# Kernel optimization log

Hardware: AMD Instinct MI355X
Metric: run time of the kernel (lower is better)

The kernel has to match this reference:

```python
"""Hybrid decoder layer: post-norm DeepNorm macaron block whose token-mixing sub-layer runs two parallel branches
(sliding-window GQA with attention sinks, and a Mamba-2 SSD mixer) on the same normalised input, merged Griffin-style by
per-channel sigmoid gates, then one output projection.

Inputs : x (BATCH, SEQ, D_MODEL) float32 plus per-layer parameters stacked along a leading DEPTH axis.
Output : (BATCH, SEQ, D_MODEL).
"""
import math
import jax, jax.numpy as jnp
from jax import lax

D_MODEL = 1024
BATCH = 2
SEQ = 8192
DEPTH = 1

N_Q_HEADS = 16
N_KV_HEADS = 4
HEAD_DIM = 64
WINDOW = 128
ATTN_BLOCK = 128
ATTN_Q = N_Q_HEADS * HEAD_DIM
ATTN_KV = N_KV_HEADS * HEAD_DIM
SSM_EXPAND = 2
D_INNER = SSM_EXPAND * D_MODEL
SSM_HEAD_DIM = 64
N_SSM_HEADS = D_INNER // SSM_HEAD_DIM
N_SSM_GROUPS = 4
HEADS_PER_GROUP = N_SSM_HEADS // N_SSM_GROUPS
D_STATE = 128
CONV_WIDTH = 4
CHUNK = 128
CONV_DIM = D_INNER + 2 * N_SSM_GROUPS * D_STATE
OFF_Q = 0
OFF_K = OFF_Q + ATTN_Q
OFF_V = OFF_K + ATTN_KV
OFF_Z = OFF_V + ATTN_KV
OFF_XBC = OFF_Z + D_INNER
OFF_DT = OFF_XBC + CONV_DIM
OFF_GA = OFF_DT + N_SSM_HEADS
OFF_GS = OFF_GA + D_MODEL
D_IN_PROJ = OFF_GS + D_MODEL
D_FF = 2816
FFN_RES_WEIGHT = 0.5
LN_EPS = 1e-5
RMS_EPS = 1e-5
DEEPNORM_ALPHA = (2.0 * DEPTH) ** 0.25
DEEPNORM_BETA = (8.0 * DEPTH) ** -0.25


def layer_norm(x, g, b):
    xf = x.astype(jnp.float32)
    mu = jnp.mean(xf, axis=-1, keepdims=True)
    var = jnp.mean(jnp.square(xf - mu), axis=-1, keepdims=True)
    y = (xf - mu) * lax.rsqrt(var + LN_EPS)
    return (y * g.astype(jnp.float32) + b.astype(jnp.float32)).astype(x.dtype)


def swiglu(x, w_gate, w_up, w_down):
    return (jax.nn.silu(x @ w_gate) * (x @ w_up)) @ w_down


def causal_depthwise_conv(u, w, b):
    y = lax.conv_general_dilated(u, w[:, None, :], window_strides=(1,), padding=[(CONV_WIDTH - 1, 0)],
                                 dimension_numbers=("NWC", "WIO", "NWC"), feature_group_count=u.shape[-1])
    return y + b


def sliding_window_sink_attention(q, k, v, sinks):
    b, s = q.shape[0], q.shape[1]
    nb = s // ATTN_BLOCK
    rep = N_Q_HEADS // N_KV_HEADS
    qb = q.reshape(b, nb, ATTN_BLOCK, N_KV_HEADS, rep, HEAD_DIM)
    kb = k.reshape(b, nb, ATTN_BLOCK, N_KV_HEADS, HEAD_DIM)
    vb = v.reshape(b, nb, ATTN_BLOCK, N_KV_HEADS, HEAD_DIM)

    def with_prev(t):
        prev = jnp.pad(t, ((0, 0), (1, 0), (0, 0), (0, 0), (0, 0)))[:, :-1]
        return jnp.concatenate([prev, t], axis=2)

    kk, vv = with_prev(kb), with_prev(vb)
    scores = jnp.einsum("bnqgrd,bnkgd->bngrqk", qb, kk).astype(jnp.float32) * (HEAD_DIM ** -0.5)
    qi = jnp.arange(ATTN_BLOCK)[:, None] + ATTN_BLOCK
    kj = jnp.arange(2 * ATTN_BLOCK)[None, :]
    diff = qi - kj
    band = (diff >= 0) & (diff < WINDOW)
    in_cur = jnp.arange(2 * ATTN_BLOCK) >= ATTN_BLOCK
    mask = band[None] & ((jnp.arange(nb)[:, None, None] > 0) | in_cur[None, None, :])
    scores = jnp.where(mask[None, :, None, None], scores, -jnp.inf)
    sink = sinks.astype(jnp.float32).reshape(N_KV_HEADS, rep)[None, None, :, :, None, None]
    sink = jnp.broadcast_to(sink, scores.shape[:-1] + (1,))
    probs = jax.nn.softmax(jnp.concatenate([scores, sink], axis=-1), axis=-1)[..., :-1]
    out = jnp.einsum("bngrqk,bnkgd->bnqgrd", probs.astype(v.dtype), vv)
    return out.reshape(b, s, ATTN_Q)


def segsum_exp(a):
    t = a.shape[-1]
    rep = jnp.broadcast_to(a[..., None], a.shape + (t,))
    strict = jnp.tril(jnp.ones((t, t), dtype=bool), -1)
    cs = jnp.cumsum(jnp.where(strict, rep, 0.0), axis=-2)
    incl = jnp.tril(jnp.ones((t, t), dtype=bool), 0)
    return jnp.exp(jnp.where(incl, cs, -jnp.inf))


def ssd_chunked(x, dt, A, B, C):
    b, L = x.shape[0], x.shape[1]
    nc = L // CHUNK
    G, K, P, N = N_SSM_GROUPS, HEADS_PER_GROUP, SSM_HEAD_DIM, D_STATE
    xdt = (x * dt[..., None]).reshape(b, nc, CHUNK, G, K, P)
    dA = (dt * A).reshape(b, nc, CHUNK, G, K).transpose(0, 1, 3, 4, 2)
    Bc = B.reshape(b, nc, CHUNK, G, N)
    Cc = C.reshape(b, nc, CHUNK, G, N)
    A_cum = jnp.cumsum(dA, axis=-1)
    Lmat = segsum_exp(dA)
    CB = jnp.einsum("bclgn,bcsgn->bcgls", Cc, Bc)
    y_diag = jnp.einsum("bcgls,bcgkls,bcsgkp->bclgkp", CB, Lmat, xdt)
    decay_states = jnp.exp(A_cum[..., -1:] - A_cum)
    states = jnp.einsum("bclgn,bcgkl,bclgkp->bcgkpn", Bc, decay_states, xdt)
    chunk_decay = jnp.exp(A_cum[..., -1])

    def step(h, inp):
        s_c, d_c = inp
        return d_c[..., None, None] * h + s_c, h

    h0 = jnp.zeros((b, G, K, P, N), dtype=x.dtype)
    _, prev = lax.scan(step, h0, (jnp.moveaxis(states, 1, 0), jnp.moveaxis(chunk_decay, 1, 0)))
    prev = jnp.moveaxis(prev, 0, 1)
    y_off = jnp.einsum("bclgn,bcgkpn,bcgkl->bclgkp", Cc, prev, jnp.exp(A_cum))
    return (y_diag + y_off).reshape(b, L, G, K, P)


def ssd_branch(z, xbc, dt_raw, conv_w, conv_b, dt_bias, a_log, d_skip, norm_w):
    b, L = z.shape[0], z.shape[1]
    xbc = jax.nn.silu(causal_depthwise_conv(xbc, conv_w, conv_b))
    xs = xbc[..., :D_INNER]
    Bs = xbc[..., D_INNER:D_INNER + N_SSM_GROUPS * D_STATE].reshape(b, L, N_SSM_GROUPS, D_STATE)
    Cs = xbc[..., D_INNER + N_SSM_GROUPS * D_STATE:].reshape(b, L, N_SSM_GROUPS, D_STATE)
    xh = xs.astype(jnp.float32).reshape(b, L, N_SSM_GROUPS, HEADS_PER_GROUP, SSM_HEAD_DIM)
    dt = jax.nn.softplus(dt_raw.astype(jnp.float32) + dt_bias.astype(jnp.float32))
    dt = dt.reshape(b, L, N_SSM_GROUPS, HEADS_PER_GROUP)
    A = -jnp.exp(a_log.astype(jnp.float32)).reshape(N_SSM_GROUPS, HEADS_PER_GROUP)
    y = ssd_chunked(xh, dt, A, Bs.astype(jnp.float32), Cs.astype(jnp.float32))
    y = y + d_skip.astype(jnp.float32).reshape(N_SSM_GROUPS, HEADS_PER_GROUP)[..., None] * xh
    u = (y.reshape(b, L, D_INNER) * jax.nn.silu(z.astype(jnp.float32))).reshape(b, L, N_SSM_GROUPS, -1)
    u = u * lax.rsqrt(jnp.mean(jnp.square(u), axis=-1, keepdims=True) + RMS_EPS)
    u = u.reshape(b, L, D_INNER) * norm_w.astype(jnp.float32)
    return u.astype(z.dtype)


def hybrid_mixer(h, w_in, conv_w, conv_b, dt_bias, a_log, d_skip, ssm_norm_w, sinks, w_attn_branch, w_ssm_branch, w_out):
    b, s = h.shape[0], h.shape[1]
    proj = h @ w_in
    q = proj[..., OFF_Q:OFF_K].reshape(b, s, N_Q_HEADS, HEAD_DIM)
    k = proj[..., OFF_K:OFF_V].reshape(b, s, N_KV_HEADS, HEAD_DIM)
    v = proj[..., OFF_V:OFF_Z].reshape(b, s, N_KV_HEADS, HEAD_DIM)
    z = proj[..., OFF_Z:OFF_XBC]
    xbc = proj[..., OFF_XBC:OFF_DT]
    dt_raw = proj[..., OFF_DT:OFF_GA]
    gate_attn = jax.nn.sigmoid(proj[..., OFF_GA:OFF_GS])
    gate_ssm = jax.nn.sigmoid(proj[..., OFF_GS:])
    y_attn = sliding_window_sink_attention(q, k, v, sinks) @ w_attn_branch
    y_ssm = ssd_branch(z, xbc, dt_raw, conv_w, conv_b, dt_bias, a_log, d_skip, ssm_norm_w) @ w_ssm_branch
    merged = gate_attn * y_attn + gate_ssm * y_ssm
    return merged @ w_out


def _normal(k, shape, scale):
    return jax.random.normal(k, shape, jnp.float32) * scale


def setup_inputs(seed: int = 0) -> dict:
    key = jax.random.key(seed)
    ks = jax.random.split(key, 32)
    ffn_in = D_MODEL ** -0.5
    ffn_out = (D_FF ** -0.5) * DEEPNORM_BETA
    u = jax.random.uniform(ks[10], (DEPTH, N_SSM_HEADS), jnp.float32)
    dt0 = jnp.exp(u * (math.log(0.1) - math.log(0.001)) + math.log(0.001))
    dt_bias = dt0 + jnp.log(-jnp.expm1(-dt0))
    return {
        "x": jax.random.normal(ks[0], (BATCH, SEQ, D_MODEL), jnp.float32),
        "ffn1_w_gate": _normal(ks[1], (DEPTH, D_MODEL, D_FF), ffn_in),
        "ffn1_w_up": _normal(ks[2], (DEPTH, D_MODEL, D_FF), ffn_in),
        "ffn1_w_down": _normal(ks[3], (DEPTH, D_FF, D_MODEL), ffn_out),
        "ln1_g": 1.0 + _normal(ks[4], (DEPTH, D_MODEL), 0.02),
        "ln1_b": _normal(ks[5], (DEPTH, D_MODEL), 0.02),
        "w_in": _normal(ks[6], (DEPTH, D_MODEL, D_IN_PROJ), D_MODEL ** -0.5),
        "conv_w": _normal(ks[7], (DEPTH, CONV_WIDTH, CONV_DIM), CONV_WIDTH ** -0.5),
        "conv_b": _normal(ks[8], (DEPTH, CONV_DIM), 0.02),
        "dt_bias": dt_bias,
        "a_log": jnp.log(jax.random.uniform(ks[11], (DEPTH, N_SSM_HEADS), jnp.float32, 1.0, 16.0)),
        "d_skip": 1.0 + _normal(ks[12], (DEPTH, N_SSM_HEADS), 0.02),
        "ssm_norm_w": 1.0 + _normal(ks[13], (DEPTH, D_INNER), 0.02),
        "sinks": _normal(ks[14], (DEPTH, N_Q_HEADS), 0.5),
        "w_attn_branch": _normal(ks[15], (DEPTH, ATTN_Q, D_MODEL), ATTN_Q ** -0.5),
        "w_ssm_branch": _normal(ks[16], (DEPTH, D_INNER, D_MODEL), D_INNER ** -0.5),
        "w_out": _normal(ks[17], (DEPTH, D_MODEL, D_MODEL), (D_MODEL ** -0.5) * DEEPNORM_BETA),
        "ln2_g": 1.0 + _normal(ks[18], (DEPTH, D_MODEL), 0.02),
        "ln2_b": _normal(ks[19], (DEPTH, D_MODEL), 0.02),
        "ffn2_w_gate": _normal(ks[20], (DEPTH, D_MODEL, D_FF), ffn_in),
        "ffn2_w_up": _normal(ks[21], (DEPTH, D_MODEL, D_FF), ffn_in),
        "ffn2_w_down": _normal(ks[22], (DEPTH, D_FF, D_MODEL), ffn_out),
        "ln3_g": 1.0 + _normal(ks[23], (DEPTH, D_MODEL), 0.02),
        "ln3_b": _normal(ks[24], (DEPTH, D_MODEL), 0.02),
    }


def reference(x, ffn1_w_gate, ffn1_w_up, ffn1_w_down, ln1_g, ln1_b, w_in, conv_w, conv_b, dt_bias, a_log, d_skip,
              ssm_norm_w, sinks, w_attn_branch, w_ssm_branch, w_out, ln2_g, ln2_b, ffn2_w_gate, ffn2_w_up,
              ffn2_w_down, ln3_g, ln3_b):
    for i in range(DEPTH):
        x = layer_norm(DEEPNORM_ALPHA * x + FFN_RES_WEIGHT * swiglu(x, ffn1_w_gate[i], ffn1_w_up[i], ffn1_w_down[i]),
                       ln1_g[i], ln1_b[i])
        mix = hybrid_mixer(x, w_in[i], conv_w[i], conv_b[i], dt_bias[i], a_log[i], d_skip[i], ssm_norm_w[i],
                           sinks[i], w_attn_branch[i], w_ssm_branch[i], w_out[i])
        x = layer_norm(DEEPNORM_ALPHA * x + mix, ln2_g[i], ln2_b[i])
        x = layer_norm(DEEPNORM_ALPHA * x + FFN_RES_WEIGHT * swiglu(x, ffn2_w_gate[i], ffn2_w_up[i], ffn2_w_down[i]),
                       ln3_g[i], ln3_b[i])
    return x
```

## Files before the change

kernel.hip:

```cpp
#include <hip/hip_runtime.h>
#include <hip/hip_cooperative_groups.h>
#include <cstdio>
#include <cstdint>
namespace cg = cooperative_groups;
namespace pg8 {
#define PG8_LAS __attribute__((address_space(3)))
typedef unsigned short bf16_t;
typedef short bf16x8 __attribute__((ext_vector_type(8)));
typedef float f32x4 __attribute__((ext_vector_type(4)));
typedef unsigned u32x4 __attribute__((ext_vector_type(4)));
constexpr int BM = 256, BK = 64, HALF = 128, HTB = HALF * BK * 2  , STAGE_BYTES = 8 * HTB, NXCD = 8, WGM = 8;

__host__ __device__ __forceinline__ int lds_byte(int r, int c) { const int st = (r >> 4) * 2 + (c >> 5), rr = r & 15, cc = c & 31, ob = rr * 64 + cc * 2; return st * 1024 + (ob ^ (((ob >> 9) & 1) << 5)); }
__host__ __device__ __forceinline__ void stage_rc(int b, int& R, int& C) { const int st = b / 1024, sb = b % 1024, swz = sb ^ (((sb >> 9) & 1) << 5); R = (st >> 1) * 16 + swz / 64; C = (st & 1) * 32 + (swz % 64) / 2; }
__host__ __device__ __forceinline__ int perm32(int rho) { const int n = rho >> 4, i = rho & 15; return 8 * (i >> 2) + 4 * n + (i & 3); }

struct Unit { int pm, pn; };
struct Gemm { const bf16_t* A; const bf16_t* Bt; int M, N, K, lda; };

struct StaticOrder {
    int nM, nN, nwg, G, c;
    __host__ __device__ void init(int M, int N, int G_, int c_) { nM = M / BM; nN = N / BM; nwg = nM * nN; G = G_; c = c_; }
    __host__ __device__ bool next(int i, Unit& u) const {
        const long L = (long)i * G + c; if (L >= nwg) return false;
// ... 287 lines not shown
        const float rstd = 1.f / sqrtf(wave_sum(s2) * (1.f / 1024.f) + LN_EPS);
#pragma unroll
        for (int j = 0; j < 4; ++j) { const f32x4 y = v[j] * rstd * gv[j] + bv[j];
            if (dstf) *((f32x4*)(dstf + (size_t)m * 1024) + lane + 64 * j) = y;
            if (dstb) { u32x2 w; w.x = cvtpk(y.x, y.y); w.y = cvtpk(y.z, y.w); *((u32x2*)(dstb + (size_t)m * 1024) + lane + 64 * j) = w; } }
    }
}
struct ConvW { f32x4 w[4][2]; f32x4 b[2]; };
__device__ __forceinline__ void conv_load_w(ConvW& cw, const float* conv_w, const float* conv_b, int xch) {
#pragma unroll
    for (int j = 0; j < 4; ++j) { cw.w[j][0] = *(const f32x4*)(conv_w + j * 3072 + xch); cw.w[j][1] = *(const f32x4*)(conv_w + j * 3072 + xch + 4); }
    cw.b[0] = *(const f32x4*)(conv_b + xch); cw.b[1] = *(const f32x4*)(conv_b + xch + 4);
}
__device__ __forceinline__ void conv8(const bf16* P, int row, int xch, const ConvW& cw, float (&o)[8]) {
    f32x4 a0 = cw.b[0], a1 = cw.b[1];
#pragma unroll
    for (int j = 0; j < 4; ++j) { const int r = row - 3 + j;
        if (r >= 0) { const u32x4 v = *(const u32x4*)(P + (size_t)r * LDP + PC_XBC + xch);
            a0[0] += cw.w[j][0][0] * bflo(v.x); a0[1] += cw.w[j][0][1] * bfhi(v.x); a0[2] += cw.w[j][0][2] * bflo(v.y); a0[3] += cw.w[j][0][3] * bfhi(v.y);
            a1[0] += cw.w[j][1][0] * bflo(v.z); a1[1] += cw.w[j][1][1] * bfhi(v.z); a1[2] += cw.w[j][1][2] * bflo(v.w); a1[3] += cw.w[j][1][3] * bfhi(v.w); } }
#pragma unroll
    for (int i = 0; i < 4; ++i) { o[i] = siluf_(a0[i]); o[4 + i] = siluf_(a1[i]); }
}
__device__ __forceinline__ void chunk_decay(const float* dtbuf, int row0, int head, float bias, float Aneg, int lane, float& dt0, float& dt1, float& ac0, float& ac1) {
    float r0 = dtbuf[(size_t)(row0 + 2 * lane) * 32 + head] + bias, r1 = dtbuf[(size_t)(row0 + 2 * lane + 1) * 32 + head] + bias;
    dt0 = fmaxf(r0, 0.f) + log1pf(__expf(-fabsf(r0))); dt1 = fmaxf(r1, 0.f) + log1pf(__expf(-fabsf(r1)));
    const float a0 = dt0 * Aneg, a1 = dt1 * Aneg;
    float s = a0 + a1;
#pragma unroll
    for (int o = 1; o < 64; o <<= 1) { const float t = __shfl_up(s, o); if (lane >= o) s += t; }
    ac1 = s; ac0 = s - a1;
}

#define XB_TMO      128
#define XB_XCNT(j)  (256  + 64 * (j))
#define XB_XSUB(j)  (1280 + 64 * (j))
#define XB_XGEN(j)  (2304 + 64 * (j))
#define XB_TOP      3328
#define XB_TOPGEN   3392
#define XCD_BAR_WORDS 3456
#define XB_SPIN_CAP (1u << 18)

__device__ __forceinline__ unsigned xb_ld(unsigned* p)              { return __hip_atomic_load(p, __ATOMIC_RELAXED, __HIP_MEMORY_SCOPE_AGENT); }
__device__ __forceinline__ unsigned xb_add(unsigned* p, unsigned v) { return __hip_atomic_fetch_add(p, v, __ATOMIC_RELAXED, __HIP_MEMORY_SCOPE_AGENT); }
__device__ __forceinline__ unsigned xb_xcc_id() { return (unsigned)__builtin_amdgcn_s_getreg((3 << 11) | 20) & 0xFu; }
#define XB_SPIN(cond, bar) do { unsigned _sp = 0; while (cond) { __builtin_amdgcn_s_sleep(1); \
// ... 104 lines not shown
    for (int dt = 0; dt < 4; ++dt) o[dt] = (f32x4){0.f, 0.f, 0.f, 0.f};
#pragma unroll
    for (int ks = 0; ks < 5; ++ks) { const bf16x8 pf = *(const LAS bf16x8*)(lds + AT_PS + w * 5376 + fr * 336 + (32 * ks + 8 * kg) * 2);
#pragma unroll
        for (int dt = 0; dt < 4; ++dt) { const bf16x8 vf = *(const LAS bf16x8*)(lds + AT_VT + (16 * dt + fr) * 560 + (16 * w + 32 * ks + 8 * kg) * 2); o[dt] = MFMA16(vf, pf, o[dt]); } }
    bf16* orow = P + (size_t)(row0 + 16 * w + fr) * LDP + PC_Q + h * 64 + 4 * kg;
#pragma unroll
    for (int dt = 0; dt < 4; ++dt) { u32x2 ow; ow.x = cvtpk(o[dt][0] * inv, o[dt][1] * inv); ow.y = cvtpk(o[dt][2] * inv, o[dt][3] * inv); *(u32x2*)(orow + 16 * dt) = ow; }
    __syncthreads();
}

constexpr int S1_BT = 0, S1_XW = 34816, S1_SW = 104448;
__device__ __forceinline__ void s1_unit(LAS unsigned char* lds, const bf16* P, const float* dtbuf, float* dec, bf16* states, int c, int g,
                                        const float* conv_w, const float* conv_b, const float* dt_bias, const float* a_log, int tid_in) {
    int tid = tid_in; asm volatile("" : "+v"(tid));
    const int lane = tid & 63, w = __builtin_amdgcn_readfirstlane(tid >> 6), fr = lane & 15, kg = lane >> 4;
    const int row0 = c * 128;
    { const int hh = 8 * g + w; const float Aneg = -__expf(a_log[hh]); float dt0, dt1, ac0, ac1;
      chunk_decay(dtbuf, row0, hh, dt_bias[hh], Aneg, lane, dt0, dt1, ac0, ac1);
      const float tot = __shfl(ac1, 63);
      LAS float* sw = (LAS float*)(lds + S1_SW) + w * 128;
      sw[2 * lane] = __expf(tot - ac0) * dt0; sw[2 * lane + 1] = __expf(tot - ac1) * dt1;
      if (lane == 63) dec[c * 32 + hh] = __expf(tot); }
    { const int ch = tid >> 5, xch = 2048 + g * 128 + ch * 8; ConvW cw; conv_load_w(cw, conv_w, conv_b, xch);
#pragma unroll 1
      for (int i = 0; i < 4; ++i) { const int l = (tid & 31) + 32 * i; float o[8]; conv8(P, row0 + l, xch, cw, o);
          LAS unsigned short* d = (LAS unsigned short*)(lds + S1_BT + (ch * 8) * 272 + l * 2);
#pragma unroll
          for (int e = 0; e < 8; e += 2) { const unsigned pw = cvtpk(o[e], o[e + 1]); d[e * 136] = (unsigned short)(pw & 0xffffu); d[(e + 1) * 136] = (unsigned short)(pw >> 16); } } }
#pragma unroll 1
    for (int half = 0; half < 2; ++half) {
        __syncthreads();
        { const int ch = tid >> 4, xch = g * 512 + half * 256 + ch * 8; const int hl = half * 4 + (ch >> 3); ConvW cw; conv_load_w(cw, conv_w, conv_b, xch);
          const LAS float* sw = (const LAS float*)(lds + S1_SW) + hl * 128;
#pragma unroll 1
          for (int i = 0; i < 8; ++i) { const int l = (tid & 15) + 16 * i; float o[8]; conv8(P, row0 + l, xch, cw, o); const float wv = sw[l];
              LAS unsigned short* d = (LAS unsigned short*)(lds + S1_XW + (ch * 8) * 272 + l * 2);
#pragma unroll
              for (int e = 0; e < 8; e += 2) { const unsigned pw = cvtpk(o[e] * wv, o[e + 1] * wv); d[e * 136] = (unsigned short)(pw & 0xffffu); d[(e + 1) * 136] = (unsigned short)(pw >> 16); } } }
        __syncthreads();
        const int hl = w >> 1, ph = w & 1;
        f32x4 acc[2][8];
#pragma unroll
        for (int pt = 0; pt < 2; ++pt)
#pragma unroll
            for (int nt = 0; nt < 8; ++nt) acc[pt][nt] = (f32x4){0.f, 0.f, 0.f, 0.f};
#pragma unroll
        for (int ks = 0; ks < 4; ++ks) { bf16x8 xf[2];
#pragma unroll
            for (int pt = 0; pt < 2; ++pt) xf[pt] = *(const LAS bf16x8*)(lds + S1_XW + (hl * 64 + ph * 32 + 16 * pt + fr) * 272 + (32 * ks + 8 * kg) * 2);
#pragma unroll
            for (int nt = 0; nt < 8; ++nt) { const bf16x8 bfr = *(const LAS bf16x8*)(lds + S1_BT + (16 * nt + fr) * 272 + (32 * ks + 8 * kg) * 2);
#pragma unroll
                for (int pt = 0; pt < 2; ++pt) acc[pt][nt] = MFMA16(bfr, xf[pt], acc[pt][nt]); } }
        const int hh = 8 * g + half * 4 + hl;
#pragma unroll
        for (int pt = 0; pt < 2; ++pt) { bf16* sp = states + ((size_t)(c * 32 + hh) * 64 + ph * 32 + 16 * pt + fr) * 128 + 4 * kg;
#pragma unroll
            for (int nt = 0; nt < 8; ++nt) { u32x2 ow; ow.x = cvtpk(acc[pt][nt][0], acc[pt][nt][1]); ow.y = cvtpk(acc[pt][nt][2], acc[pt][nt][3]); *(u32x2*)(sp + 16 * nt) = ow; } }
    }
    __syncthreads();
}
__device__ __forceinline__ void scan_phase(bf16* states, const float* dec, int gtid, int nthr) {
    for (int e = gtid; e < 131072; e += nthr) { const int head = e >> 12; unsigned* p = (unsigned*)states + (size_t)head * 4096 + (e & 4095);
        float h0 = 0.f, h1 = 0.f;
#pragma unroll 8
        for (int c = 0; c < 64; ++c) { const float d = dec[c * 32 + head]; const unsigned v = p[(size_t)c * 131072]; p[(size_t)c * 131072] = cvtpk(h0, h1); h0 = d * h0 + bflo(v); h1 = d * h1 + bfhi(v); } }
}
constexpr int S3_CS = 0, S3_R = 34816, S3_AC = 104448, S3_DT = 108544;
__device__ __forceinline__ void s3_unit(LAS unsigned char* lds, bf16* P, const float* dtbuf, const bf16* states, int c, int g,
                                        const float* conv_w, const float* conv_b, const float* dt_bias, const float* a_log, const float* d_skip, const float* norm_w, int tid_in) {
    int tid = tid_in; asm volatile("" : "+v"(tid));
    const int lane = tid & 63, w = __builtin_amdgcn_readfirstlane(tid >> 6), fr = lane & 15, kg = lane >> 4;
    const int row0 = c * 128;
    { const int hh = 8 * g + w; const float Aneg = -__expf(a_log[hh]); float dt0, dt1, ac0, ac1;
      chunk_decay(dtbuf, row0, hh, dt_bias[hh], Aneg, lane, dt0, dt1, ac0, ac1);
      LAS float* ac = (LAS float*)(lds + S3_AC) + w * 128; LAS float* dv = (LAS float*)(lds + S3_DT) + w * 128;
      ac[2 * lane] = ac0; ac[2 * lane + 1] = ac1; dv[2 * lane] = dt0; dv[2 * lane + 1] = dt1; }
#pragma unroll 1
    for (int which = 0; which < 2; ++which) { const int ch = tid & 15, xch = (which ? 2048 : 2560) + g * 128 + ch * 8; ConvW cw; conv_load_w(cw, conv_w, conv_b, xch);
        const int base = which ? S3_R : S3_CS;
#pragma unroll 1
        for (int i = 0; i < 4; ++i) { const int l = (tid >> 4) + 32 * i; float o[8]; conv8(P, row0 + l, xch, cw, o);
            u32x4 pw; pw.x = cvtpk(o[0], o[1]); pw.y = cvtpk(o[2], o[3]); pw.z = cvtpk(o[4], o[5]); pw.w = cvtpk(o[6], o[7]);
            *(LAS u32x4*)(lds + base + l * 272 + ch * 16) = pw; } }
    __syncthreads();
    bf16x8 cf[4];
#pragma unroll
    for (int ks = 0; ks < 4; ++ks) cf[ks] = *(const LAS bf16x8*)(lds + S3_CS + (16 * w + fr) * 272 + (32 * ks + 8 * kg) * 2);
    f32x4 cb[8];
#pragma unroll
    for (int ts = 0; ts < 8; ++ts) { f32x4 acc = {0.f, 0.f, 0.f, 0.f};
        if (ts <= w) {
#pragma unroll
            for (int ks = 0; ks < 4; ++ks) { const bf16x8 bfr = *(const LAS bf16x8*)(lds + S3_R + (16 * ts + fr) * 272 + (32 * ks + 8 * kg) * 2); acc = MFMA16(bfr, cf[ks], acc); } }
        cb[ts] = acc; }
    float ssq[4] = {0.f, 0.f, 0.f, 0.f};
    const int lme = 16 * w + fr;
#pragma unroll 1
    for (int hidx = 0; hidx < 8; ++hidx) {
        if ((hidx & 3) == 0) {
            __syncthreads();
            { const int half = hidx >> 2; const int ch = tid >> 4, xch = g * 512 + half * 256 + ch * 8; ConvW cw; conv_load_w(cw, conv_w, conv_b, xch);
#pragma unroll 1
              for (int i = 0; i < 8; ++i) { const int l = (tid & 15) + 16 * i; float o[8]; conv8(P, row0 + l, xch, cw, o);
                  LAS unsigned short* d = (LAS unsigned short*)(lds + S3_R + (ch * 8) * 272 + l * 2);
#pragma unroll
                  for (int e = 0; e < 8; e += 2) { const unsigned pw = cvtpk(o[e], o[e + 1]); d[e * 136] = (unsigned short)(pw & 0xffffu); d[(e + 1) * 136] = (unsigned short)(pw >> 16); } } }
            __syncthreads();
        }
        const int hl = hidx & 3, hh = 8 * g + hidx;
        const LAS float* ac = (const LAS float*)(lds + S3_AC) + hidx * 128; const LAS float* dv = (const LAS float*)(lds + S3_DT) + hidx * 128;
        const float acl = ac[lme];
        f32x4 accD[4], accO[4];
#pragma unroll
        for (int pt = 0; pt < 4; ++pt) { accD[pt] = (f32x4){0.f, 0.f, 0.f, 0.f}; accO[pt] = (f32x4){0.f, 0.f, 0.f, 0.f}; }
#pragma unroll
        for (int ks = 0; ks < 4; ++ks) {
            if (2 * ks <= w) { float mv[8];
#pragma unroll
                for (int tsub = 0; tsub < 2; ++tsub) { const int ts = 2 * ks + tsub; const f32x4 as = *(const LAS f32x4*)(ac + 16 * ts + 4 * kg), ds = *(const LAS f32x4*)(dv + 16 * ts + 4 * kg);
#pragma unroll
                    for (int j = 0; j < 4; ++j) { const int sidx = 16 * ts + 4 * kg + j; mv[4 * tsub + j] = (sidx <= lme) ? cb[ts][j] * __expf(acl - as[j]) * ds[j] : 0.f; } }
                u32x4 mw; mw.x = cvtpk(mv[0], mv[1]); mw.y = cvtpk(mv[2], mv[3]); mw.z = cvtpk(mv[4], mv[5]); mw.w = cvtpk(mv[6], mv[7]);
                const bf16x8 mf = __builtin_bit_cast(bf16x8, mw);
#pragma unroll
                for (int pt = 0; pt < 4; ++pt) { const int chan = hl * 64 + 16 * pt + fr;
                    const u32x2 lo = *(const LAS u32x2*)(lds + S3_R + chan * 272 + (32 * ks + 4 * kg) * 2), hi = *(const LAS u32x2*)(lds + S3_R + chan * 272 + (32 * ks + 16 + 4 * kg) * 2);
                    const u32x4 xw = {lo.x, lo.y, hi.x, hi.y}; accD[pt] = MFMA16(mf, __builtin_bit_cast(bf16x8, xw), accD[pt]); } } }
#pragma unroll
        for (int pt = 0; pt < 4; ++pt) { const bf16* pp = states + ((size_t)(c * 32 + hh) * 64 + 16 * pt + fr) * 128 + 8 * kg;
#pragma unroll
            for (int ks = 0; ks < 4; ++ks) { const bf16x8 pf = *(const bf16x8*)(pp + 32 * ks); accO[pt] = MFMA16(cf[ks], pf, accO[pt]); }
            asm volatile("" ::: "memory"); }
        const f32x4 al = *(const LAS f32x4*)(ac + 16 * w + 4 * kg); f32x4 ea;
#pragma unroll
        for (int j = 0; j < 4; ++j) ea[j] = __expf(al[j]);
        const float Dh = d_skip[hh];
#pragma unroll
        for (int pt = 0; pt < 4; ++pt) { const u32x2 xv = *(const LAS u32x2*)(lds + S3_R + (hl * 64 + 16 * pt + fr) * 272 + (16 * w + 4 * kg) * 2);
            const float xs[4] = {bflo(xv.x), bfhi(xv.x), bflo(xv.y), bfhi(xv.y)};
            bf16* zp = P + (size_t)(row0 + 16 * w + 4 * kg) * LDP + PC_Z + hh * 64 + 16 * pt + fr;
#pragma unroll
            for (int j = 0; j < 4; ++j) { const float y = accD[pt][j] + ea[j] * accO[pt][j] + Dh * xs[j]; const float z = __uint_as_float((unsigned)zp[(size_t)j * LDP] << 16);
                const unsigned ub = cvtpk(y * siluf_(z), 0.f) & 0xffffu; const float ur = __uint_as_float(ub << 16); ssq[j] += ur * ur; zp[(size_t)j * LDP] = (bf16)ub; } }
    }
    float rs[4];
#pragma unroll
    for (int j = 0; j < 4; ++j) { float v = ssq[j]; v += __shfl_xor(v, 1); v += __shfl_xor(v, 2); v += __shfl_xor(v, 4); v += __shfl_xor(v, 8); rs[j] = 1.0f / sqrtf(v * (1.0f / 512.0f) + RMS_EPS); }
#pragma unroll 1
    for (int hidx = 0; hidx < 8; ++hidx)
#pragma unroll
        for (int pt = 0; pt < 4; ++pt) { const int col = (8 * g + hidx) * 64 + 16 * pt + fr; const float nw = norm_w[col];
            bf16* up = P + (size_t)(row0 + 16 * w + 4 * kg) * LDP + PC_Z + col;
#pragma unroll
            for (int j = 0; j < 4; ++j) { const float u = __uint_as_float((unsigned)up[(size_t)j * LDP] << 16); up[(size_t)j * LDP] = (bf16)(cvtpk(u * rs[j] * nw, 0.f) & 0xffffu); } }
    __syncthreads();
}
struct Args { const float* in[24]; float* out; unsigned char* ws; };
__global__ void __launch_bounds__(NTHR, 2) mega_fwd(Args a) {
    extern __shared__ __attribute__((aligned(16))) unsigned char lds_raw[];
    LAS unsigned char* lds = (LAS unsigned char*)lds_raw;
    cg::grid_group grid = cg::this_grid();
    const int tid = threadIdx.x, lane = tid & 63, wave = __builtin_amdgcn_readfirstlane(tid >> 6);
    const int G = gridDim.x, bid = blockIdx.x, gw = bid * NWAVES + wave, NGW = G * NWAVES, gtid = bid * NTHR + tid, nthr = G * NTHR;
    unsigned char* ws = a.ws; unsigned char* dob = (unsigned char*)a.out;
    const float* x = a.in[0];
    bf16* Wgu = (bf16*)(ws + WS_WGU); bf16* Wd = (bf16*)(ws + WS_WD); bf16* Win = (bf16*)(ws + WS_WIN); bf16* Wcat = (bf16*)(ws + WS_WCAT); bf16* Wout = (bf16*)(ws + WS_WOUT);
    float* x1f = (float*)(ws + WS_X1F); bf16* big = (bf16*)(ws + WS_BIG); float* dtbuf = (float*)(ws + WS_DT); float* dec = (float*)(ws + WS_DEC);
    bf16* xb = (bf16*)(dob + DO_XB); bf16* states = (bf16*)(dob + DO_ST);
    LAS float* scr = (LAS float*)(lds + wave * 16384);
    volatile LAS unsigned* MISC = (volatile LAS unsigned*)(lds + LDS_BYTES - 64);
    if (tid < 16) MISC[tid] = 0u;
    __syncthreads();
    XcdBarrier bar = xcd_barrier_post((unsigned*)(ws + WS_CTL) , MISC + 8);

    ffn_weight_items(a.in[1], a.in[2], a.in[3], Wgu, Wd, scr, gw, NGW, lane);
    for (int it = gw; it < 16 * 273; it += NGW) { const int kb = it / 273, nb = it % 273, n0 = nb * 32; tr_item(a.in[6], 8736, kb * 64, n0, Win, 1024, map_in(n0), kb * 64, scr, lane); }
    for (int it = gw; it < 512 + 1024 + 512; it += NGW) { int r = it;
        if (r < 512) { tr_item(a.in[14], 1024, (r >> 5) * 64, (r & 31) * 32, Wcat, 1024, (r & 31) * 32, (r >> 5) * 64, scr, lane); continue; } r -= 512;
        if (r < 1024) { tr_item(a.in[15], 1024, (r >> 5) * 64, (r & 31) * 32, Wcat + (size_t)1024 * 1024, 2048, (r & 31) * 32, (r >> 5) * 64, scr, lane); continue; } r -= 1024;
        tr_item(a.in[16], 1024, (r >> 5) * 64, (r & 31) * 32, Wout, 1024, (r & 31) * 32, (r >> 5) * 64, scr, lane); }
    for (int i = gtid; i < 224 * 1024 / 8; i += nthr) *((u32x4*)(Win + (size_t)8736 * 1024) + i) = (u32x4){0u, 0u, 0u, 0u};
    for (int i = gtid; i < M * 1024 / 8; i += nthr) { const f32x4 v0 = *((const f32x4*)x + 2 * (size_t)i), v1 = *((const f32x4*)x + 2 * (size_t)i + 1);
        u32x4 o; o.x = cvtpk(v0.x, v0.y); o.y = cvtpk(v0.z, v0.w); o.z = cvtpk(v1.x, v1.y); o.w = cvtpk(v1.z, v1.w); *((u32x4*)xb + i) = o; }
    grid.sync();
#ifndef SKIP_GEMM1
    { pg8::Gemm g{xb, Wgu, M, 2 * DFF, 1024, 1024}; pg8::StaticOrder S; S.init(M, 2 * DFF, G, bid); pg8::EpiSwiGLU E{0, big, DFF};
      pg8::gemm_phase<pg8::EpiSwiGLU, pg8::StaticOrder, true, true>(lds, g, S, E); }
#endif
    xcd_barrier(bar);
#ifndef SKIP_GEMM2
    { pg8::Gemm g{big, Wd, M, 1024, DFF, DFF}; pg8::StaticOrder S; S.init(M, 1024, G, bid); pg8::EpiResid E{0, x, x1f, 1024, ALPHA, 0.5f};
      pg8::gemm_phase<pg8::EpiResid, pg8::StaticOrder, true, true>(lds, g, S, E); }
#endif
    xcd_barrier(bar);
    ln_rows(x1f, x1f, xb, a.in[4], a.in[5], M, gw, NGW, lane);
    xcd_barrier(bar);
#pragma unroll 1
    for (int b = 0; b < 2; ++b) {
#ifndef SKIP_GEMM3
        { pg8::Gemm g{xb + (size_t)b * MB * 1024, Win, MB, NPROJ, 1024, 1024}; pg8::StaticOrder S; S.init(MB, NPROJ, G, bid); pg8::EpiInProj E{0, big, LDP, dtbuf};
          pg8::gemm_phase<pg8::EpiInProj, pg8::StaticOrder, true, true>(lds, g, S, E); }
#endif
        xcd_barrier(bar);
#ifndef SKIP_S1
        for (int u = bid; u < 256; u += G) s1_unit(lds, big, dtbuf, dec, states, u >> 2, u & 3, a.in[7], a.in[8], a.in[9], a.in[10], tid);
#endif
#ifndef SKIP_ATTN
        for (int u = bid; u < 1024; u += G) attn_unit(lds, big, u >> 4, u & 15, a.in[13][u & 15], tid);
#endif
        xcd_barrier(bar);
        scan_phase(states, dec, gtid, nthr);
        xcd_barrier(bar);
#ifndef SKIP_S3
        for (int u = bid; u < 256; u += G) s3_unit(lds, big, dtbuf, states, u >> 2, u & 3, a.in[7], a.in[8], a.in[9], a.in[10], a.in[11], a.in[12], tid);
#endif
        xcd_barrier(bar);
#ifndef SKIP_G4
        { pg8::Gemm g{big + PC_Q, Wcat, MB, 1024, 1024, LDP}; pg8::StaticOrder S; S.init(MB, 1024, G, bid); pg8::EpiGate<0> E{0, big + PC_GA, LDP, PC_GS - PC_GA};
          pg8::gemm_phase<pg8::EpiGate<0>, pg8::StaticOrder, true, true>(lds, g, S, E); }
        { pg8::Gemm g{big + PC_Z, Wcat + (size_t)1024 * 1024, MB, 1024, 2048, LDP}; pg8::StaticOrder S; S.init(MB, 1024, G, bid); pg8::EpiGate<1> E{0, big + PC_GA, LDP, PC_GS - PC_GA};
          pg8::gemm_phase<pg8::EpiGate<1>, pg8::StaticOrder, true, true>(lds, g, S, E); }
#endif
        xcd_barrier(bar);
#ifndef SKIP_GEMM4
        { float* xr = x1f + (size_t)b * MB * 1024; pg8::Gemm g{big + PC_GA, Wout, MB, 1024, 1024, LDP}; pg8::StaticOrder S; S.init(MB, 1024, G, bid); pg8::EpiResid E{0, xr, xr, 1024, ALPHA, 1.0f};
          pg8::gemm_phase<pg8::EpiResid, pg8::StaticOrder, true, true>(lds, g, S, E); }
#endif
        xcd_barrier(bar);
    }
    ffn_weight_items(a.in[19], a.in[20], a.in[21], Wgu, Wd, scr, gw, NGW, lane);
    ln_rows(x1f, x1f, xb, a.in[17], a.in[18], M, gw, NGW, lane);
    xcd_barrier(bar);
#ifndef SKIP_GEMM5
    { pg8::Gemm g{xb, Wgu, M, 2 * DFF, 1024, 1024}; pg8::StaticOrder S; S.init(M, 2 * DFF, G, bid); pg8::EpiSwiGLU E{0, big, DFF};
      pg8::gemm_phase<pg8::EpiSwiGLU, pg8::StaticOrder, true, true>(lds, g, S, E); }
#endif
    xcd_barrier(bar);
#ifndef SKIP_GEMM6
    { pg8::Gemm g{big, Wd, M, 1024, DFF, DFF}; pg8::StaticOrder S; S.init(M, 1024, G, bid); pg8::EpiResid E{0, x1f, a.out, 1024, ALPHA, 0.5f};
      pg8::gemm_phase<pg8::EpiResid, pg8::StaticOrder, true, true>(lds, g, S, E); }
#endif
    xcd_barrier(bar);
    ln_rows(a.out, a.out, nullptr, a.in[22], a.in[23], M, gw, NGW, lane);
}

extern "C" void kernel_launch(void* const* d_in, const int* in_sizes, int n_in, void* d_out, int out_size, void* d_ws, size_t ws_size, hipStream_t stream) {
    static int grid = 0;
    if (grid == 0) {
        if (n_in != 24 || out_size != M * 1024 || ws_size < WS_END) { fprintf(stderr, "kernel_launch: unexpected shapes (n_in %d out %d ws %zu)\n", n_in, out_size, ws_size); grid = -1; return; }
        int dev = 0, cus = 0, per_cu = 0;
        (void)hipGetDevice(&dev); (void)hipDeviceGetAttribute(&cus, hipDeviceAttributeMultiprocessorCount, dev);
        (void)hipFuncSetAttribute((const void*)mega_fwd, hipFuncAttributeMaxDynamicSharedMemorySize, LDS_BYTES);
        (void)hipOccupancyMaxActiveBlocksPerMultiprocessor(&per_cu, (const void*)mega_fwd, NTHR, LDS_BYTES);
        if (per_cu < 1) per_cu = 1;
        grid = cus * per_cu; if (grid > 256) grid = 256;
        (void)hipGetLastError();
    }
    if (grid < 0) return;
    if (hipMemsetAsync((char*)d_ws + WS_CTL, 0, 65536, stream) != hipSuccess) { fprintf(stderr, "memset failed\n"); return; }
    Args a{};
    for (int i = 0; i < 24; ++i) a.in[i] = (const float*)d_in[i];
    a.out = (float*)d_out; a.ws = (unsigned char*)d_ws;
    void* args[] = {&a};
    hipError_t e = hipLaunchCooperativeKernel((const void*)mega_fwd, dim3(grid), dim3(NTHR), args, LDS_BYTES, stream);
    if (e != hipSuccess) fprintf(stderr, "cooperative launch failed: %s (grid %d)\n", hipGetErrorString(e), grid);
}
```

Baseline: 1.756 ms.

## Register-block SSD conv staging and rematerialize kernel args to cut register pressure

Replaces the per-row causal-conv staging in the SSD chunk units with a conv_tile8 helper. Each thread loads 11 consecutive rows once and produces 8 outputs, so overlapping taps are reused from registers and packed LDS stores replace scalar 16-bit ones. The kernel also rereads input pointers and workspace bases from the kernarg segment and recomputes thread ids per phase instead of keeping them live, and reloads the C fragments inside the head loop, all aimed at lowering VGPR/SGPR pressure in the persistent megakernel. The cost is more scalar loads and more LDS reads, and a larger register footprint inside the conv helper.

```diff
diff --git a/kernel.hip b/kernel.hip
--- a/kernel.hip
+++ b/kernel.hip
@@ -333,6 +333,35 @@
 #pragma unroll
     for (int i = 0; i < 4; ++i) { o[i] = siluf_(a0[i]); o[4 + i] = siluf_(a1[i]); }
 }
+template <bool TR> __device__ __forceinline__ void conv_tile8(LAS unsigned char* dst, const bf16* P, int row0, int xch, int cgl, int lr,
+                                                           const float* conv_w, const float* conv_b, const LAS float* sw) {
+    ConvW cw; conv_load_w(cw, conv_w, conv_b, xch);
+    u32x4 raw[11];
+#pragma unroll
+    for (int k = 0; k < 11; ++k) { const int r = row0 + lr * 8 - 3 + k; raw[k] = (r >= 0) ? *(const u32x4*)(P + (size_t)r * LDP + PC_XBC + xch) : (u32x4){0u, 0u, 0u, 0u}; }
+    unsigned pk[8][2];
+#pragma unroll
+    for (int lp = 0; lp < 4; ++lp) { float o[2][8];
+#pragma unroll
+        for (int q = 0; q < 2; ++q) { f32x4 a0 = cw.b[0], a1 = cw.b[1];
+#pragma unroll
+            for (int j = 0; j < 4; ++j) { const u32x4 v = raw[2 * lp + q + j];
+                a0[0] += cw.w[j][0][0] * bflo(v.x); a0[1] += cw.w[j][0][1] * bfhi(v.x); a0[2] += cw.w[j][0][2] * bflo(v.y); a0[3] += cw.w[j][0][3] * bfhi(v.y);
+                a1[0] += cw.w[j][1][0] * bflo(v.z); a1[1] += cw.w[j][1][1] * bfhi(v.z); a1[2] += cw.w[j][1][2] * bflo(v.w); a1[3] += cw.w[j][1][3] * bfhi(v.w); }
+            const float sc = sw ? sw[lr * 8 + 2 * lp + q] : 1.0f;
+#pragma unroll
+            for (int i = 0; i < 4; ++i) { o[q][i] = siluf_(a0[i]) * sc; o[q][4 + i] = siluf_(a1[i]) * sc; } }
+        if (TR) {
+#pragma unroll
+            for (int e = 0; e < 8; ++e) pk[e][lp & 1] = cvtpk(o[0][e], o[1][e]);
+            if (lp & 1) {
+#pragma unroll
+                for (int e = 0; e < 8; ++e) *(LAS u32x2*)(dst + (cgl * 8 + e) * 272 + lr * 16 + (lp >> 1) * 8) = (u32x2){pk[e][0], pk[e][1]}; }
+        } else {
+#pragma unroll
+            for (int q = 0; q < 2; ++q) { u32x4 pw; pw.x = cvtpk(o[q][0], o[q][1]); pw.y = cvtpk(o[q][2], o[q][3]); pw.z = cvtpk(o[q][4], o[q][5]); pw.w = cvtpk(o[q][6], o[q][7]);
+                *(LAS u32x4*)(dst + (lr * 8 + 2 * lp + q) * 272 + cgl * 16) = pw; } } }
+}
 __device__ __forceinline__ void chunk_decay(const float* dtbuf, int row0, int head, float bias, float Aneg, int lane, float& dt0, float& dt1, float& ac0, float& ac1) {
     float r0 = dtbuf[(size_t)(row0 + 2 * lane) * 32 + head] + bias, r1 = dtbuf[(size_t)(row0 + 2 * lane + 1) * 32 + head] + bias;
     dt0 = fmaxf(r0, 0.f) + log1pf(__expf(-fabsf(r0))); dt1 = fmaxf(r1, 0.f) + log1pf(__expf(-fabsf(r1)));
@@ -483,22 +512,12 @@
       LAS float* sw = (LAS float*)(lds + S1_SW) + w * 128;
       sw[2 * lane] = __expf(tot - ac0) * dt0; sw[2 * lane + 1] = __expf(tot - ac1) * dt1;
       if (lane == 63) dec[c * 32 + hh] = __expf(tot); }
-    { const int ch = tid >> 5, xch = 2048 + g * 128 + ch * 8; ConvW cw; conv_load_w(cw, conv_w, conv_b, xch);
-#pragma unroll 1
-      for (int i = 0; i < 4; ++i) { const int l = (tid & 31) + 32 * i; float o[8]; conv8(P, row0 + l, xch, cw, o);
-          LAS unsigned short* d = (LAS unsigned short*)(lds + S1_BT + (ch * 8) * 272 + l * 2);
-#pragma unroll
-          for (int e = 0; e < 8; e += 2) { const unsigned pw = cvtpk(o[e], o[e + 1]); d[e * 136] = (unsigned short)(pw & 0xffffu); d[(e + 1) * 136] = (unsigned short)(pw >> 16); } } }
+    __syncthreads();
+    if (tid < 256) { const int lr = tid & 15, cg = tid >> 4; conv_tile8<true>(lds + S1_BT, P, row0, 2048 + g * 128 + cg * 8, cg, lr, conv_w, conv_b, nullptr); }
 #pragma unroll 1
     for (int half = 0; half < 2; ++half) {
-        __syncthreads();
-        { const int ch = tid >> 4, xch = g * 512 + half * 256 + ch * 8; const int hl = half * 4 + (ch >> 3); ConvW cw; conv_load_w(cw, conv_w, conv_b, xch);
-          const LAS float* sw = (const LAS float*)(lds + S1_SW) + hl * 128;
-#pragma unroll 1
-          for (int i = 0; i < 8; ++i) { const int l = (tid & 15) + 16 * i; float o[8]; conv8(P, row0 + l, xch, cw, o); const float wv = sw[l];
-              LAS unsigned short* d = (LAS unsigned short*)(lds + S1_XW + (ch * 8) * 272 + l * 2);
-#pragma unroll
-              for (int e = 0; e < 8; e += 2) { const unsigned pw = cvtpk(o[e] * wv, o[e + 1] * wv); d[e * 136] = (unsigned short)(pw & 0xffffu); d[(e + 1) * 136] = (unsigned short)(pw >> 16); } } }
+        if (half) __syncthreads();
+        { const int lr = tid & 15, cg = tid >> 4; conv_tile8<true>(lds + S1_XW, P, row0, g * 512 + half * 256 + cg * 8, cg, lr, conv_w, conv_b, (const LAS float*)(lds + S1_SW) + (half * 4 + (cg >> 3)) * 128); }
         __syncthreads();
         const int hl = w >> 1, ph = w & 1;
         f32x4 acc[2][8];
@@ -538,36 +557,27 @@
       chunk_decay(dtbuf, row0, hh, dt_bias[hh], Aneg, lane, dt0, dt1, ac0, ac1);
       LAS float* ac = (LAS float*)(lds + S3_AC) + w * 128; LAS float* dv = (LAS float*)(lds + S3_DT) + w * 128;
       ac[2 * lane] = ac0; ac[2 * lane + 1] = ac1; dv[2 * lane] = dt0; dv[2 * lane + 1] = dt1; }
-#pragma unroll 1
-    for (int which = 0; which < 2; ++which) { const int ch = tid & 15, xch = (which ? 2048 : 2560) + g * 128 + ch * 8; ConvW cw; conv_load_w(cw, conv_w, conv_b, xch);
-        const int base = which ? S3_R : S3_CS;
-#pragma unroll 1
-        for (int i = 0; i < 4; ++i) { const int l = (tid >> 4) + 32 * i; float o[8]; conv8(P, row0 + l, xch, cw, o);
-            u32x4 pw; pw.x = cvtpk(o[0], o[1]); pw.y = cvtpk(o[2], o[3]); pw.z = cvtpk(o[4], o[5]); pw.w = cvtpk(o[6], o[7]);
-            *(LAS u32x4*)(lds + base + l * 272 + ch * 16) = pw; } }
-    __syncthreads();
-    bf16x8 cf[4];
+    { const int which = tid >> 8, t2 = tid & 255, cg = t2 & 15, lr = t2 >> 4;
+      conv_tile8<false>(lds + (which ? S3_R : S3_CS), P, row0, (which ? 2048 : 2560) + g * 128 + cg * 8, cg, lr, conv_w, conv_b, nullptr); }
+    __syncthreads();
+    f32x4 cb[8];
+    { bf16x8 cf[4];
 #pragma unroll
     for (int ks = 0; ks < 4; ++ks) cf[ks] = *(const LAS bf16x8*)(lds + S3_CS + (16 * w + fr) * 272 + (32 * ks + 8 * kg) * 2);
-    f32x4 cb[8];
 #pragma unroll
     for (int ts = 0; ts < 8; ++ts) { f32x4 acc = {0.f, 0.f, 0.f, 0.f};
         if (ts <= w) {
 #pragma unroll
             for (int ks = 0; ks < 4; ++ks) { const bf16x8 bfr = *(const LAS bf16x8*)(lds + S3_R + (16 * ts + fr) * 272 + (32 * ks + 8 * kg) * 2); acc = MFMA16(bfr, cf[ks], acc); } }
-        cb[ts] = acc; }
+        cb[ts] = acc; } }
+    asm volatile("" ::: "memory");
     float ssq[4] = {0.f, 0.f, 0.f, 0.f};
     const int lme = 16 * w + fr;
 #pragma unroll 1
     for (int hidx = 0; hidx < 8; ++hidx) {
         if ((hidx & 3) == 0) {
             __syncthreads();
-            { const int half = hidx >> 2; const int ch = tid >> 4, xch = g * 512 + half * 256 + ch * 8; ConvW cw; conv_load_w(cw, conv_w, conv_b, xch);
-#pragma unroll 1
-              for (int i = 0; i < 8; ++i) { const int l = (tid & 15) + 16 * i; float o[8]; conv8(P, row0 + l, xch, cw, o);
-                  LAS unsigned short* d = (LAS unsigned short*)(lds + S3_R + (ch * 8) * 272 + l * 2);
-#pragma unroll
-                  for (int e = 0; e < 8; e += 2) { const unsigned pw = cvtpk(o[e], o[e + 1]); d[e * 136] = (unsigned short)(pw & 0xffffu); d[(e + 1) * 136] = (unsigned short)(pw >> 16); } } }
+            { const int half = hidx >> 2, lr = tid & 15, cg = tid >> 4; conv_tile8<true>(lds + S3_R, P, row0, g * 512 + half * 256 + cg * 8, cg, lr, conv_w, conv_b, nullptr); }
             __syncthreads();
         }
         const int hl = hidx & 3, hh = 8 * g + hidx;
@@ -589,11 +599,14 @@
                 for (int pt = 0; pt < 4; ++pt) { const int chan = hl * 64 + 16 * pt + fr;
                     const u32x2 lo = *(const LAS u32x2*)(lds + S3_R + chan * 272 + (32 * ks + 4 * kg) * 2), hi = *(const LAS u32x2*)(lds + S3_R + chan * 272 + (32 * ks + 16 + 4 * kg) * 2);
                     const u32x4 xw = {lo.x, lo.y, hi.x, hi.y}; accD[pt] = MFMA16(mf, __builtin_bit_cast(bf16x8, xw), accD[pt]); } } }
+        { bf16x8 cf2[4];
+#pragma unroll
+          for (int ks = 0; ks < 4; ++ks) cf2[ks] = *(const LAS bf16x8*)(lds + S3_CS + (16 * w + fr) * 272 + (32 * ks + 8 * kg) * 2);
 #pragma unroll
         for (int pt = 0; pt < 4; ++pt) { const bf16* pp = states + ((size_t)(c * 32 + hh) * 64 + 16 * pt + fr) * 128 + 8 * kg;
 #pragma unroll
-            for (int ks = 0; ks < 4; ++ks) { const bf16x8 pf = *(const bf16x8*)(pp + 32 * ks); accO[pt] = MFMA16(cf[ks], pf, accO[pt]); }
-            asm volatile("" ::: "memory"); }
+            for (int ks = 0; ks < 4; ++ks) { const bf16x8 pf = *(const bf16x8*)(pp + 32 * ks); accO[pt] = MFMA16(cf2[ks], pf, accO[pt]); }
+            asm volatile("" ::: "memory"); } }
         const f32x4 al = *(const LAS f32x4*)(ac + 16 * w + 4 * kg); f32x4 ea;
 #pragma unroll
         for (int j = 0; j < 4; ++j) ea[j] = __expf(al[j]);
@@ -618,95 +631,121 @@
             for (int j = 0; j < 4; ++j) { const float u = __uint_as_float((unsigned)up[(size_t)j * LDP] << 16); up[(size_t)j * LDP] = (bf16)(cvtpk(u * rs[j] * nw, 0.f) & 0xffffu); } }
     __syncthreads();
 }
+typedef __attribute__((address_space(4))) const char* kptr_t;
+typedef void* vp_t; typedef __attribute__((address_space(4))) const vp_t* kpp_t;
+#define KARG_PTR(off) ({ kptr_t kp_ = (kptr_t)__builtin_amdgcn_kernarg_segment_ptr(); asm volatile("" : "+s"(kp_)); *(kpp_t)(kp_ + (off)); })
+#define IN(i) ((const float*)KARG_PTR(8 * (i)))
+#define OUTP ((float*)KARG_PTR(192))
+#define WSP ((unsigned char*)KARG_PTR(200))
+#define Wgu ((bf16*)(WSP + WS_WGU))
+#define Wd ((bf16*)(WSP + WS_WD))
+#define Win ((bf16*)(WSP + WS_WIN))
+#define Wcat ((bf16*)(WSP + WS_WCAT))
+#define Wout ((bf16*)(WSP + WS_WOUT))
+#define x1f ((float*)(WSP + WS_X1F))
+#define big ((bf16*)(WSP + WS_BIG))
+#define dtbuf ((float*)(WSP + WS_DT))
+#define dec ((float*)(WSP + WS_DEC))
+#define xb ((bf16*)((unsigned char*)OUTP + DO_XB))
+#define states ((bf16*)((unsigned char*)OUTP + DO_ST))
 struct Args { const float* in[24]; float* out; unsigned char* ws; };
 __global__ void __launch_bounds__(NTHR, 2) mega_fwd(Args a) {
     extern __shared__ __attribute__((aligned(16))) unsigned char lds_raw[];
     LAS unsigned char* lds = (LAS unsigned char*)lds_raw;
     cg::grid_group grid = cg::this_grid();
-    const int tid = threadIdx.x, lane = tid & 63, wave = __builtin_amdgcn_readfirstlane(tid >> 6);
-    const int G = gridDim.x, bid = blockIdx.x, gw = bid * NWAVES + wave, NGW = G * NWAVES, gtid = bid * NTHR + tid, nthr = G * NTHR;
-    unsigned char* ws = a.ws; unsigned char* dob = (unsigned char*)a.out;
-    const float* x = a.in[0];
-    bf16* Wgu = (bf16*)(ws + WS_WGU); bf16* Wd = (bf16*)(ws + WS_WD); bf16* Win = (bf16*)(ws + WS_WIN); bf16* Wcat = (bf16*)(ws + WS_WCAT); bf16* Wout = (bf16*)(ws + WS_WOUT);
-    float* x1f = (float*)(ws + WS_X1F); bf16* big = (bf16*)(ws + WS_BIG); float* dtbuf = (float*)(ws + WS_DT); float* dec = (float*)(ws + WS_DEC);
-    bf16* xb = (bf16*)(dob + DO_XB); bf16* states = (bf16*)(dob + DO_ST);
-    LAS float* scr = (LAS float*)(lds + wave * 16384);
+    const int G = gridDim.x, bid = blockIdx.x, NGW = G * NWAVES, nthr = G * NTHR;
+#define TID_FRESH() ({ int t_ = threadIdx.x; asm volatile("" : "+v"(t_)); t_; })
+#define PHASE_IDS const int tid = TID_FRESH(); const int lane = tid & 63, wave = __builtin_amdgcn_readfirstlane(tid >> 6), gw = bid * NWAVES + wave, gtid = bid * NTHR + tid; (void)lane; (void)gw; (void)gtid; LAS float* scr = (LAS float*)(lds + wave * 16384); (void)scr;
     volatile LAS unsigned* MISC = (volatile LAS unsigned*)(lds + LDS_BYTES - 64);
-    if (tid < 16) MISC[tid] = 0u;
-    __syncthreads();
-    XcdBarrier bar = xcd_barrier_post((unsigned*)(ws + WS_CTL) , MISC + 8);
-
-    ffn_weight_items(a.in[1], a.in[2], a.in[3], Wgu, Wd, scr, gw, NGW, lane);
-    for (int it = gw; it < 16 * 273; it += NGW) { const int kb = it / 273, nb = it % 273, n0 = nb * 32; tr_item(a.in[6], 8736, kb * 64, n0, Win, 1024, map_in(n0), kb * 64, scr, lane); }
+    if (threadIdx.x < 16) MISC[threadIdx.x] = 0u;
+    __syncthreads();
+    (void)xcd_barrier_post((unsigned*)(WSP + WS_CTL), MISC + 8);
+#define GRID_BAR() do { XcdBarrier b_; b_.bar = (unsigned*)(WSP + WS_CTL); b_.x = xb_xcc_id(); b_.st = (volatile LAS unsigned*)(lds + LDS_BYTES - 64) + 8; xcd_barrier(b_); } while (0)
+
+    { PHASE_IDS
+    ffn_weight_items(IN(1), IN(2), IN(3), Wgu, Wd, scr, gw, NGW, lane);
+    for (int it = gw; it < 16 * 273; it += NGW) { const int kb = it / 273, nb = it % 273, n0 = nb * 32; tr_item(IN(6), 8736, kb * 64, n0, Win, 1024, map_in(n0), kb * 64, scr, lane); }
     for (int it = gw; it < 512 + 1024 + 512; it += NGW) { int r = it;
-        if (r < 512) { tr_item(a.in[14], 1024, (r >> 5) * 64, (r & 31) * 32, Wcat, 1024, (r & 31) * 32, (r >> 5) * 64, scr, lane); continue; } r -= 512;
-        if (r < 1024) { tr_item(a.in[15], 1024, (r >> 5) * 64, (r & 31) * 32, Wcat + (size_t)1024 * 1024, 2048, (r & 31) * 32, (r >> 5) * 64, scr, lane); continue; } r -= 1024;
-        tr_item(a.in[16], 1024, (r >> 5) * 64, (r & 31) * 32, Wout, 1024, (r & 31) * 32, (r >> 5) * 64, scr, lane); }
+        if (r < 512) { tr_item(IN(14), 1024, (r >> 5) * 64, (r & 31) * 32, Wcat, 1024, (r & 31) * 32, (r >> 5) * 64, scr, lane); continue; } r -= 512;
+        if (r < 1024) { tr_item(IN(15), 1024, (r >> 5) * 64, (r & 31) * 32, Wcat + (size_t)1024 * 1024, 2048, (r & 31) * 32, (r >> 5) * 64, scr, lane); continue; } r -= 1024;
+        tr_item(IN(16), 1024, (r >> 5) * 64, (r & 31) * 32, Wout, 1024, (r & 31) * 32, (r >> 5) * 64, scr, lane); }
     for (int i = gtid; i < 224 * 1024 / 8; i += nthr) *((u32x4*)(Win + (size_t)8736 * 1024) + i) = (u32x4){0u, 0u, 0u, 0u};
-    for (int i = gtid; i < M * 1024 / 8; i += nthr) { const f32x4 v0 = *((const f32x4*)x + 2 * (size_t)i), v1 = *((const f32x4*)x + 2 * (size_t)i + 1);
-        u32x4 o; o.x = cvtpk(v0.x, v0.y); o.y = cvtpk(v0.z, v0.w); o.z = cvtpk(v1.x, v1.y); o.w = cvtpk(v1.z, v1.w); *((u32x4*)xb + i) = o; }
+    { const float* xin = IN(0); bf16* xbo = xb;
+    for (int i = gtid; i < M * 1024 / 8; i += nthr) { const f32x4 v0 = *((const f32x4*)xin + 2 * (size_t)i), v1 = *((const f32x4*)xin + 2 * (size_t)i + 1);
+        u32x4 o; o.x = cvtpk(v0.x, v0.y); o.y = cvtpk(v0.z, v0.w); o.z = cvtpk(v1.x, v1.y); o.w = cvtpk(v1.z, v1.w); *((u32x4*)xbo + i) = o; } } }
     grid.sync();
 #ifndef SKIP_GEMM1
     { pg8::Gemm g{xb, Wgu, M, 2 * DFF, 1024, 1024}; pg8::StaticOrder S; S.init(M, 2 * DFF, G, bid); pg8::EpiSwiGLU E{0, big, DFF};
       pg8::gemm_phase<pg8::EpiSwiGLU, pg8::StaticOrder, true, true>(lds, g, S, E); }
 #endif
-    xcd_barrier(bar);
+    GRID_BAR();
 #ifndef SKIP_GEMM2
-    { pg8::Gemm g{big, Wd, M, 1024, DFF, DFF}; pg8::StaticOrder S; S.init(M, 1024, G, bid); pg8::EpiResid E{0, x, x1f, 1024, ALPHA, 0.5f};
+    { pg8::Gemm g{big, Wd, M, 1024, DFF, DFF}; pg8::StaticOrder S; S.init(M, 1024, G, bid); pg8::EpiResid E{0, IN(0), x1f, 1024, ALPHA, 0.5f};
       pg8::gemm_phase<pg8::EpiResid, pg8::StaticOrder, true, true>(lds, g, S, E); }
 #endif
-    xcd_barrier(bar);
-    ln_rows(x1f, x1f, xb, a.in[4], a.in[5], M, gw, NGW, lane);
-    xcd_barrier(bar);
+    GRID_BAR();
+    { PHASE_IDS ln_rows(x1f, x1f, xb, IN(4), IN(5), M, gw, NGW, lane); }
+    GRID_BAR();
 #pragma unroll 1
     for (int b = 0; b < 2; ++b) {
 #ifndef SKIP_GEMM3
         { pg8::Gemm g{xb + (size_t)b * MB * 1024, Win, MB, NPROJ, 1024, 1024}; pg8::StaticOrder S; S.init(MB, NPROJ, G, bid); pg8::EpiInProj E{0, big, LDP, dtbuf};
           pg8::gemm_phase<pg8::EpiInProj, pg8::StaticOrder, true, true>(lds, g, S, E); }
 #endif
-        xcd_barrier(bar);
+        GRID_BAR();
 #ifndef SKIP_S1
-        for (int u = bid; u < 256; u += G) s1_unit(lds, big, dtbuf, dec, states, u >> 2, u & 3, a.in[7], a.in[8], a.in[9], a.in[10], tid);
+        for (int u = bid; u < 256; u += G) s1_unit(lds, big, dtbuf, dec, states, u >> 2, u & 3, IN(7), IN(8), IN(9), IN(10), threadIdx.x);
 #endif
 #ifndef SKIP_ATTN
-        for (int u = bid; u < 1024; u += G) attn_unit(lds, big, u >> 4, u & 15, a.in[13][u & 15], tid);
-#endif
-        xcd_barrier(bar);
-        scan_phase(states, dec, gtid, nthr);
-        xcd_barrier(bar);
+        for (int u = bid; u < 1024; u += G) attn_unit(lds, big, u >> 4, u & 15, IN(13)[u & 15], threadIdx.x);
+#endif
+        GRID_BAR();
+        { PHASE_IDS scan_phase(states, dec, gtid, nthr); }
+        GRID_BAR();
 #ifndef SKIP_S3
-        for (int u = bid; u < 256; u += G) s3_unit(lds, big, dtbuf, states, u >> 2, u & 3, a.in[7], a.in[8], a.in[9], a.in[10], a.in[11], a.in[12], tid);
-#endif
-        xcd_barrier(bar);
+        for (int u = bid; u < 256; u += G) s3_unit(lds, big, dtbuf, states, u >> 2, u & 3, IN(7), IN(8), IN(9), IN(10), IN(11), IN(12), threadIdx.x);
+#endif
+        GRID_BAR();
 #ifndef SKIP_G4
         { pg8::Gemm g{big + PC_Q, Wcat, MB, 1024, 1024, LDP}; pg8::StaticOrder S; S.init(MB, 1024, G, bid); pg8::EpiGate<0> E{0, big + PC_GA, LDP, PC_GS - PC_GA};
           pg8::gemm_phase<pg8::EpiGate<0>, pg8::StaticOrder, true, true>(lds, g, S, E); }
         { pg8::Gemm g{big + PC_Z, Wcat + (size_t)1024 * 1024, MB, 1024, 2048, LDP}; pg8::StaticOrder S; S.init(MB, 1024, G, bid); pg8::EpiGate<1> E{0, big + PC_GA, LDP, PC_GS - PC_GA};
           pg8::gemm_phase<pg8::EpiGate<1>, pg8::StaticOrder, true, true>(lds, g, S, E); }
 #endif
-        xcd_barrier(bar);
+        GRID_BAR();
 #ifndef SKIP_GEMM4
         { float* xr = x1f + (size_t)b * MB * 1024; pg8::Gemm g{big + PC_GA, Wout, MB, 1024, 1024, LDP}; pg8::StaticOrder S; S.init(MB, 1024, G, bid); pg8::EpiResid E{0, xr, xr, 1024, ALPHA, 1.0f};
           pg8::gemm_phase<pg8::EpiResid, pg8::StaticOrder, true, true>(lds, g, S, E); }
 #endif
-        xcd_barrier(bar);
-    }
-    ffn_weight_items(a.in[19], a.in[20], a.in[21], Wgu, Wd, scr, gw, NGW, lane);
-    ln_rows(x1f, x1f, xb, a.in[17], a.in[18], M, gw, NGW, lane);
-    xcd_barrier(bar);
+        GRID_BAR();
+    }
+    { PHASE_IDS ffn_weight_items(IN(19), IN(20), IN(21), Wgu, Wd, scr, gw, NGW, lane);
+      ln_rows(x1f, x1f, xb, IN(17), IN(18), M, gw, NGW, lane); }
+    GRID_BAR();
 #ifndef SKIP_GEMM5
     { pg8::Gemm g{xb, Wgu, M, 2 * DFF, 1024, 1024}; pg8::StaticOrder S; S.init(M, 2 * DFF, G, bid); pg8::EpiSwiGLU E{0, big, DFF};
       pg8::gemm_phase<pg8::EpiSwiGLU, pg8::StaticOrder, true, true>(lds, g, S, E); }
 #endif
-    xcd_barrier(bar);
+    GRID_BAR();
 #ifndef SKIP_GEMM6
-    { pg8::Gemm g{big, Wd, M, 1024, DFF, DFF}; pg8::StaticOrder S; S.init(M, 1024, G, bid); pg8::EpiResid E{0, x1f, a.out, 1024, ALPHA, 0.5f};
+    { pg8::Gemm g{big, Wd, M, 1024, DFF, DFF}; pg8::StaticOrder S; S.init(M, 1024, G, bid); pg8::EpiResid E{0, x1f, OUTP, 1024, ALPHA, 0.5f};
       pg8::gemm_phase<pg8::EpiResid, pg8::StaticOrder, true, true>(lds, g, S, E); }
 #endif
-    xcd_barrier(bar);
-    ln_rows(a.out, a.out, nullptr, a.in[22], a.in[23], M, gw, NGW, lane);
-}
-
+    GRID_BAR();
+    { PHASE_IDS ln_rows(OUTP, OUTP, nullptr, IN(22), IN(23), M, gw, NGW, lane); }
+}
+
+#undef Wgu
+#undef Wd
+#undef Win
+#undef Wcat
+#undef Wout
+#undef x1f
+#undef big
+#undef dtbuf
+#undef dec
+#undef xb
+#undef states
 extern "C" void kernel_launch(void* const* d_in, const int* in_sizes, int n_in, void* d_out, int out_size, void* d_ws, size_t ws_size, hipStream_t stream) {
     static int grid = 0;
     if (grid == 0) {
```

Result: faster. 1.659 ms (-5.5%).
